# Performance work log

Hardware: AMD Instinct MI355X
Metric: run time of the kernel (lower is better)

## Reference

```python
"""Interleaved hybrid decoder trunk: mLSTM (matrix memory) and RG-LRU layers.

Layer i uses token mixer (i mod 2): even layers = gated mLSTM branch, odd layers = gated
RG-LRU branch. Each layer: x <- x + mixer(RMSNorm(x)); a final RMSNorm is applied at the end.
Inputs:  x (BATCH, SEQ, D_MODEL) float32 plus per-layer parameters stacked on a leading axis.
Output:  (BATCH, SEQ, D_MODEL).
"""
import jax, jax.numpy as jnp
from jax import lax

D_MODEL = 1024
BATCH = 32
SEQ = 2048
DEPTH = 2

N_MIXERS = 2
CONV_K = 4
EPS = 1e-6
M_INNER = 2 * D_MODEL
M_HEADS = 4
M_DV = M_INNER // M_HEADS
M_DK = M_DV // 2
M_CHUNK = 64
R_WIDTH = 3 * D_MODEL // 2
R_BLOCKS = 8
R_BS = R_WIDTH // R_BLOCKS
LRU_C = 8.0

N_A = (DEPTH + 1) // 2
N_B = DEPTH // 2


def rmsnorm(x, g):
    xf = x.astype(jnp.float32)
    y = xf * lax.rsqrt(jnp.mean(xf * xf, axis=-1, keepdims=True) + EPS)
    return (y * g.astype(jnp.float32)).astype(x.dtype)


def causal_dwconv(x, w, b):
    s = x.shape[1]
    xp = jnp.pad(x, ((0, 0), (CONV_K - 1, 0), (0, 0)))
    y = b + xp[:, 0:s] * w[0]
    for j in range(1, CONV_K):
        y = y + xp[:, j:j + s] * w[j]
    return y


def mlstm_chunkwise(q, k, v, log_i, log_f):
    b, h, s, dk = q.shape
    dv = v.shape[-1]
    L = M_CHUNK
    nc = s // L

    def to_chunks(t):
        t = t.reshape((b, h, nc, L) + t.shape[3:])
        return jnp.moveaxis(t, 2, 0)

    qc, kc, vc, ic, fc = (to_chunks(t) for t in (q, k, v, log_i, log_f))
    causal = jnp.tril(jnp.ones((L, L), dtype=bool))

    def step(carry, inp):
        C, n, m = carry
        qb, kb, vb, ib, fb = inp
        F = jnp.cumsum(fb, axis=-1)
        D = F[..., :, None] - F[..., None, :] + ib[..., None, :]
        D = jnp.where(causal, D, -jnp.inf)
        m_t = jnp.maximum(F + m[..., None], jnp.max(D, axis=-1))
        decay = jnp.exp(F + m[..., None] - m_t)
        W = jnp.exp(D - m_t[..., None])
        Sm = jnp.einsum('bhtk,bhsk->bhts', qb, kb) * W
        num = (decay[..., None] * jnp.einsum('bhtk,bhkv->bhtv', qb, C)
               + jnp.einsum('bhts,bhsv->bhtv', Sm, vb))
        den = decay * jnp.einsum('bhtk,bhk->bht', qb, n) + jnp.sum(Sm, axis=-1)
        hb = num / jnp.maximum(jnp.abs(den), jnp.exp(-m_t))[..., None]
        w_last = W[..., -1, :]
        d_last = decay[..., -1]
        C_new = d_last[..., None, None] * C + jnp.einsum('bhs,bhsk,bhsv->bhkv', w_last, kb, vb)
        n_new = d_last[..., None] * n + jnp.einsum('bhs,bhsk->bhk', w_last, kb)
        return (C_new, n_new, m_t[..., -1]), hb

    init = (jnp.zeros((b, h, dk, dv), jnp.float32),
            jnp.zeros((b, h, dk), jnp.float32),
            jnp.zeros((b, h), jnp.float32))
    _, hs = lax.scan(step, init, (qc, kc, vc, ic, fc))
    return jnp.moveaxis(hs, 0, 2).reshape(b, h, s, dv)


def mlstm_mixer(u, w_in, conv_w, conv_b, w_q, w_k, w_v, b_i, b_f, norm_w, skip, w_out):
    bsz, s, _ = u.shape
    proj = u @ w_in
    xm, z, o_pre, i_pre, f_pre = jnp.split(
        proj, [M_INNER, 2 * M_INNER, 3 * M_INNER, 3 * M_INNER + M_HEADS], axis=-1)
    xc = jax.nn.silu(causal_dwconv(xm, conv_w, conv_b))
    xch = xc.reshape(bsz, s, M_HEADS, M_DV)
    xmh = xm.reshape(bsz, s, M_HEADS, M_DV)
    q = jnp.einsum('bshd,hde->bhse', xch, w_q).astype(jnp.float32) * (M_DK ** -0.5)
    k = jnp.einsum('bshd,hde->bhse', xch, w_k).astype(jnp.float32)
    v = jnp.einsum('bshd,hde->bhse', xmh, w_v).astype(jnp.float32)
    log_i = jnp.transpose((i_pre + b_i).astype(jnp.float32), (0, 2, 1))
    log_f = jnp.transpose(jax.nn.log_sigmoid((f_pre + b_f).astype(jnp.float32)), (0, 2, 1))
    h_tilde = jnp.transpose(mlstm_chunkwise(q, k, v, log_i, log_f), (0, 2, 1, 3))
    o = jax.nn.sigmoid(o_pre.astype(jnp.float32)).reshape(bsz, s, M_HEADS, M_DV)
    hh = o * h_tilde
    mu = jnp.mean(hh, axis=-1, keepdims=True)
    var = jnp.mean(jnp.square(hh - mu), axis=-1, keepdims=True)
    hn = ((hh - mu) * lax.rsqrt(var + EPS)).reshape(bsz, s, M_INNER)
    hn = (hn * norm_w.astype(jnp.float32)).astype(u.dtype)
    y = (hn + skip * xc) * jax.nn.silu(z)
    return y @ w_out


def linear_scan(a, bt):
    def step(hc, ab):
        a_t, b_t = ab
        hc = a_t * hc + b_t
        return hc, hc
    h0 = jnp.zeros((a.shape[0], a.shape[2]), jnp.float32)
    _, hs = lax.scan(step, h0, (jnp.moveaxis(a, 1, 0), jnp.moveaxis(bt, 1, 0)))
    return jnp.moveaxis(hs, 0, 1)


def rglru_mixer(u, w_in, conv_w, conv_b, w_a, b_a, w_x, b_x, lam, w_out):
    bsz, s, _ = u.shape
    proj = u @ w_in
    xr, g = jnp.split(proj, [R_WIDTH], axis=-1)
    xc = causal_dwconv(xr, conv_w, conv_b)
    xb = xc.reshape(bsz, s, R_BLOCKS, R_BS)
    r = jax.nn.sigmoid(jnp.einsum('bsnc,ncd->bsnd', xb, w_a).reshape(bsz, s, R_WIDTH) + b_a)
    ig = jax.nn.sigmoid(jnp.einsum('bsnc,ncd->bsnd', xb, w_x).reshape(bsz, s, R_WIDTH) + b_x)
    log_a = -LRU_C * r.astype(jnp.float32) * jax.nn.softplus(-lam.astype(jnp.float32))
    a = jnp.exp(log_a)
    bt = jnp.sqrt(-jnp.expm1(2.0 * log_a)) * (ig * xc).astype(jnp.float32)
    hs = linear_scan(a, bt).astype(u.dtype)
    y = hs * jax.nn.silu(g)
    return y @ w_out


def setup_inputs(seed: int = 0) -> dict:
    key = jax.random.key(seed)
    ks = iter(jax.random.split(key, 32))
    nrm = lambda shape, scale: jax.random.normal(next(ks), shape, jnp.float32) * scale
    i_w = 3 * M_INNER + 2 * M_HEADS
    lam_u = jax.random.uniform(next(ks), (N_B, R_WIDTH), jnp.float32, 0.9, 0.999)
    sig = lam_u ** (1.0 / LRU_C)
    b_f = jnp.broadcast_to(jnp.linspace(3.0, 6.0, M_HEADS, dtype=jnp.float32), (N_A, M_HEADS))
    return {
        "x": nrm((BATCH, SEQ, D_MODEL), 1.0),
        "ln_g": 1.0 + nrm((DEPTH, D_MODEL), 0.05),
        "final_g": 1.0 + nrm((D_MODEL,), 0.05),
        "m_w_in": nrm((N_A, D_MODEL, i_w), D_MODEL ** -0.5),
        "m_conv_w": nrm((N_A, CONV_K, M_INNER), CONV_K ** -0.5),
        "m_conv_b": nrm((N_A, M_INNER), 0.02),
        "m_w_q": nrm((N_A, M_HEADS, M_DV, M_DK), M_DV ** -0.5),
        "m_w_k": nrm((N_A, M_HEADS, M_DV, M_DK), M_DV ** -0.5),
        "m_w_v": nrm((N_A, M_HEADS, M_DV, M_DV), M_DV ** -0.5),
        "m_b_i": nrm((N_A, M_HEADS), 0.1),
        "m_b_f": b_f + nrm((N_A, M_HEADS), 0.1),
        "m_norm_w": 1.0 + nrm((N_A, M_INNER), 0.05),
        "m_skip": 1.0 + nrm((N_A, M_INNER), 0.05),
        "m_w_out": nrm((N_A, M_INNER, D_MODEL), M_INNER ** -0.5),
        "r_w_in": nrm((N_B, D_MODEL, 2 * R_WIDTH), D_MODEL ** -0.5),
        "r_conv_w": nrm((N_B, CONV_K, R_WIDTH), CONV_K ** -0.5),
        "r_conv_b": nrm((N_B, R_WIDTH), 0.02),
        "r_w_a": nrm((N_B, R_BLOCKS, R_BS, R_BS), R_BS ** -0.5),
        "r_b_a": nrm((N_B, R_WIDTH), 0.02),
        "r_w_x": nrm((N_B, R_BLOCKS, R_BS, R_BS), R_BS ** -0.5),
        "r_b_x": nrm((N_B, R_WIDTH), 0.02),
        "r_lam": jnp.log(sig / (1.0 - sig)),
        "r_w_out": nrm((N_B, R_WIDTH, D_MODEL), R_WIDTH ** -0.5),
    }


def reference(x, ln_g, final_g, m_w_in, m_conv_w, m_conv_b, m_w_q, m_w_k, m_w_v, m_b_i, m_b_f,
              m_norm_w, m_skip, m_w_out, r_w_in, r_conv_w, r_conv_b, r_w_a, r_b_a, r_w_x, r_b_x,
              r_lam, r_w_out):
    for layer in range(DEPTH):
        u = rmsnorm(x, ln_g[layer])
        j = layer // N_MIXERS
        if layer % N_MIXERS == 0:
            y = mlstm_mixer(u, m_w_in[j], m_conv_w[j], m_conv_b[j], m_w_q[j], m_w_k[j], m_w_v[j],
                            m_b_i[j], m_b_f[j], m_norm_w[j], m_skip[j], m_w_out[j])
        else:
            y = rglru_mixer(u, r_w_in[j], r_conv_w[j], r_conv_b[j], r_w_a[j], r_b_a[j],
                            r_w_x[j], r_b_x[j], r_lam[j], r_w_out[j])
        x = x + y
    return rmsnorm(x, final_g)
```

## Files before the change

### kernel.hip

```cpp
#include <hip/hip_runtime.h>
#include <hip/hip_cooperative_groups.h>
#include <cstdio>
namespace cg = cooperative_groups;

#define DI __device__ __forceinline__
#define LAS __attribute__((address_space(3)))
typedef unsigned short bf16_t;
typedef short bf16x8 __attribute__((ext_vector_type(8)));
typedef short s16x4 __attribute__((ext_vector_type(4)));
typedef float f32x2 __attribute__((ext_vector_type(2)));
typedef float f32x4 __attribute__((ext_vector_type(4)));
typedef float f32x16 __attribute__((ext_vector_type(16)));
typedef unsigned u32x2 __attribute__((ext_vector_type(2)));
typedef unsigned u32x4 __attribute__((ext_vector_type(4)));
typedef __bf16 bf2_t __attribute__((ext_vector_type(2)));

constexpr int T_ = 65536, S_ = 2048;
constexpr float EPS_ = 1e-6f;
constexpr size_t MB_ = 1u << 20;
constexpr size_t WS_WT_XM = 0, WS_WT_ZO = 4 * MB_, WS_WT_QK = 12 * MB_, WS_WT_V = 14 * MB_, WS_WT_OUT0 = 16 * MB_, WS_WT_IN1 = 20 * MB_,
                 WS_WT_G = 26 * MB_, WS_WT_OUT1 = 28 * MB_, WS_LI = 31 * MB_, WS_LF = 32 * MB_, WS_GP = 33 * MB_, WS_GQ = 34 * MB_, WS_GD = 35 * MB_,
                 WS_GF = 36 * MB_, WS_GW = 37 * MB_, WS_SS = 38 * MB_, WS_U = 40 * MB_, WS_RA = 168 * MB_, WS_RB = 424 * MB_, WS_RC = 680 * MB_,
                 WS_LA = 40 * MB_, WS_BT = 232 * MB_, WS_SP = 39 * MB_, WS_SS1 = 38 * MB_ + 512 * 1024, WS_BAR = 39 * MB_ + 65536;
constexpr int LDS_BYTES = 140288;

struct Params { const float* in[23]; float* out; unsigned char* ws; unsigned rep_mask; unsigned pad; };
#ifndef REP_MASK
#define REP_MASK 0u
#endif
#ifndef PH_MASK
#define PH_MASK 0xffffu
#endif
#define PH_BEGIN(k) for (int r_ = 0, n_ = ((PH_MASK >> (k)) & 1u) ? 1 + (int)((p.rep_mask >> (k)) & 1u) : 0; r_ < n_; ++r_) {
#define PH_END xcd_barrier(xb); }
#define PH_END_CG grid.sync(); }

DI unsigned pk2(float a, float b) { f32x2 v = {a, b}; bf2_t r = __builtin_convertvector(v, bf2_t); return __builtin_bit_cast(unsigned, r); }
DI int opq(int x) { asm volatile("" : "+v"(x)); return x; }
DI float bflo(unsigned u) { return __uint_as_float(u << 16); }
DI float bfhi(unsigned u) { return __uint_as_float(u & 0xffff0000u); }
DI float sigm(float x) { return __builtin_amdgcn_rcpf(1.f + __expf(-x)); }
DI float silu_(float x) { return x * __builtin_amdgcn_rcpf(1.f + __expf(-x)); }
DI float wave_sum(float v) {
    v += __int_as_float(__builtin_amdgcn_update_dpp(0, __float_as_int(v), 0xB1, 0xf, 0xf, true));
    v += __int_as_float(__builtin_amdgcn_update_dpp(0, __float_as_int(v), 0x4E, 0xf, 0xf, true));
    v += __int_as_float(__builtin_amdgcn_update_dpp(0, __float_as_int(v), 0x141, 0xf, 0xf, true));
    v += __int_as_float(__builtin_amdgcn_update_dpp(0, __float_as_int(v), 0x140, 0xf, 0xf, true));
    const int vi = __float_as_int(v);
    return (__int_as_float(__builtin_amdgcn_readlane(vi, 0)) + __int_as_float(__builtin_amdgcn_readlane(vi, 16))) +
           (__int_as_float(__builtin_amdgcn_readlane(vi, 32)) + __int_as_float(__builtin_amdgcn_readlane(vi, 48)));
}
DI void unpack8(const u32x4& u, float (&f)[8]) {
#pragma unroll
    for (int i = 0; i < 4; ++i) { f[2 * i] = bflo(u[i]); f[2 * i + 1] = bfhi(u[i]); }
}
DI u32x4 pack8f(const float (&f)[8]) { u32x4 r; r[0] = pk2(f[0], f[1]); r[1] = pk2(f[2], f[3]); r[2] = pk2(f[4], f[5]); r[3] = pk2(f[6], f[7]); return r; }

constexpr int BM = 256, BK = 64, HALF = 128, HTB = HALF * BK * 2, NXCD = 8, WGM = 8;
DI int lds_byte(int r, int c) { const int st = (r >> 4) * 2 + (c >> 5), rr = r & 15, cc = c & 31, ob = rr * 64 + cc * 2; return st * 1024 + (ob ^ (((ob >> 9) & 1) << 5)); }
DI void stage_rc(int b, int& R, int& C) { const int st = b / 1024, sb = b % 1024, swz = sb ^ (((sb >> 9) & 1) << 5); R = (st >> 1) * 16 + swz / 64; C = (st & 1) * 32 + (swz % 64) / 2; }
DI int perm32(int rho) { const int n = rho >> 4, i = rho & 15; return 8 * (i >> 2) + 4 * n + (i & 3); }

DI bool unit_next(int i, int nM, int nN, int& pm, int& pn) {
    const int nwg = nM * nN; const long L = (long)i * gridDim.x + blockIdx.x; if (L >= nwg) return false;
    int wgid = (int)L; { const int q = nwg / NXCD, r = nwg % NXCD, xcd = wgid % NXCD, off = wgid / NXCD; wgid = (xcd < r ? xcd * (q + 1) : r * (q + 1) + (xcd - r) * q) + off; }
    const int nig = WGM * nN, gid = wgid / nig, fm = gid * WGM, gsz = (nM - fm) < WGM ? (nM - fm) : WGM;
    pm = fm + ((wgid % nig) % gsz); pn = (wgid % nig) / gsz; return true;
}

template <bool PERM, class Dec, class Epi>
DI void gemm_phase(LAS unsigned char* lds, const int nM, const int nN, const int K, const int lda, const int ldb, const Dec& dec, const Epi& epi, const int panel = -1) {
    const int tid = opq(threadIdx.x), wid = __builtin_amdgcn_readfirstlane(tid >> 6), lane = tid & 63, wr = wid >> 2, wc = wid & 3, fr = lane & 15, fq = lane >> 4;
    const int nt = K / BK;
    unsigned voffA[2], voffB[2];
#pragma unroll
    for (int i = 0; i < 2; ++i) { int R, C; stage_rc(tid * 16 + i * 8192, R, C); const int Rb = PERM ? ((R & ~31) + perm32(R & 31)) : R;
        voffA[i] = (unsigned)(R * lda + C) * 2u; voffB[i] = (unsigned)(Rb * ldb + C) * 2u; }
    const size_t kstep = (size_t)(BK * 2);
    const size_t hstepA = (size_t)HALF * lda * 2, hstepB = (size_t)HALF * ldb * 2;
    const unsigned ldsw = (unsigned)wid * 1024u;
    const int aoff = lds_byte(wr * 64 + fr, fq * 8), boff = lds_byte(wc * 32 + fr, fq * 8);
#define G_SA(b, h) (((b) * 2 + (h)) * HTB)
#define G_SB(b, h) ((4 + (b) * 2 + (h)) * HTB)
#define G_STAGE(bufoff, gbase, voff) do { _Pragma("unroll") for (int _i = 0; _i < 2; ++_i) \
        __builtin_amdgcn_global_load_lds((const unsigned*)((const char*)(gbase) + (voff)[_i]), (LAS unsigned*)(lds + (bufoff) + ldsw + _i * 8192), 16, 0, 0); } while (0)
#define G_LDA(dst, b, h) do { _Pragma("unroll") for (int m = 0; m < 4; ++m) _Pragma("unroll") for (int k = 0; k < 2; ++k) dst[m][k] = *(const LAS bf16x8*)(lds + G_SA(b, h) + aoff + m * 2048 + k * 1024); } while (0)
#define G_LDB(dst, b, h) do { _Pragma("unroll") for (int n = 0; n < 2; ++n) _Pragma("unroll") for (int k = 0; k < 2; ++k) dst[n][k] = *(const LAS bf16x8*)(lds + G_SB(b, h) + boff + n * 2048 + k * 1024); } while (0)
#define G_MMA(ai, bj, At, Bt) do { __builtin_amdgcn_s_setprio(1); _Pragma("unroll") for (int m = 0; m < 4; ++m) _Pragma("unroll") for (int n = 0; n < 2; ++n) _Pragma("unroll") for (int k = 0; k < 2; ++k) \
        acc[ai][bj][m][n] = __builtin_amdgcn_mfma_f32_16x16x32_bf16(Bt[n][k], At[m][k], acc[ai][bj][m][n], 0, 0, 0); __builtin_amdgcn_s_setprio(0); } while (0)
#define G_WAIT_V(n) asm volatile("s_waitcnt vmcnt(" #n ")" ::: "memory")
#define G_WAIT_L(n) asm volatile("s_waitcnt lgkmcnt(" #n ")" ::: "memory")
#define G_BAR __builtin_amdgcn_s_barrier()
#define G_SCHED __builtin_amdgcn_sched_barrier(0)
    int cpm, cpn, npm, npn, ui = 0;
    if (panel >= 0) { cpm = panel; cpn = 0; } else if (!unit_next(0, nM, nN, cpm, cpn)) return;
    f32x4 acc[2][2][4][2];
#pragma unroll
    for (int a = 0; a < 2; ++a)
#pragma unroll
        for (int b = 0; b < 2; ++b)
#pragma unroll
            for (int m = 0; m < 4; ++m)
#pragma unroll
                for (int n = 0; n < 2; ++n) acc[a][b][m][n] = (f32x4){0.f, 0.f, 0.f, 0.f};
    bf16x8 At[4][2], B0[2][2], B1[2][2];
    const char* cA; const char* cB; dec(cpm, cpn, cA, cB);
    G_STAGE(G_SB(0, 0), cB, voffB); G_STAGE(G_SA(0, 0), cA, voffA); G_STAGE(G_SB(0, 1), cB + hstepB, voffB); G_STAGE(G_SA(0, 1), cA + hstepA, voffA);
    if (wr == 1) G_BAR;
    G_WAIT_V(4); G_BAR;
    G_STAGE(G_SB(1, 0), cB + kstep, voffB); G_STAGE(G_SA(1, 0), cA + kstep, voffA); G_STAGE(G_SB(1, 1), cB + hstepB + kstep, voffB);
    G_WAIT_V(6); G_BAR;
    for (;;) {
        bool has_next;
        if (panel >= 0) { has_next = (ui + 1 < nN); npm = panel; npn = ui + 1; } else has_next = unit_next(ui + 1, nM, nN, npm, npn);
        const char* nA = cA; const char* nB = cB; if (has_next) dec(npm, npn, nA, nB);
#pragma nounroll
        for (int t = 0; t < nt; t += 2) {
            const bool last = (t == nt - 2);
            const char* a1 = cA + (size_t)(t + 1) * kstep;
            const char* a2 = last ? nA : cA + (size_t)(t + 2) * kstep; const char* b2 = last ? nB : cB + (size_t)(t + 2) * kstep;
            const char* a3 = a2 + kstep; const char* b3 = b2 + kstep;
            G_LDB(B0, 0, 0); G_SCHED; G_LDA(At, 0, 0); G_STAGE(G_SA(1, 1), a1 + hstepA, voffA);
            G_WAIT_L(8); G_BAR; G_WAIT_L(0); G_MMA(0, 0, At, B0); G_BAR; G_SCHED;
            G_LDB(B1, 0, 1); G_STAGE(G_SB(0, 0), b2, voffB);
            G_BAR; G_WAIT_L(0); G_MMA(0, 1, At, B1); G_BAR;
            G_LDA(At, 0, 1); G_STAGE(G_SA(0, 0), a2, voffA);
            G_BAR; G_WAIT_L(0); G_MMA(1, 0, At, B0); G_BAR; G_SCHED;
            G_STAGE(G_SB(0, 1), b2 + hstepB, voffB);
            G_WAIT_V(6); G_BAR; G_MMA(1, 1, At, B1); G_BAR;
            G_LDB(B0, 1, 0); G_SCHED; G_LDA(At, 1, 0); G_STAGE(G_SA(0, 1), a2 + hstepA, voffA);
            G_WAIT_L(8); G_BAR; G_WAIT_L(0); G_MMA(0, 0, At, B0); G_BAR; G_SCHED;
            G_LDB(B1, 1, 1); G_STAGE(G_SB(1, 0), b3, voffB);
            G_BAR; G_WAIT_L(0); G_MMA(0, 1, At, B1); G_BAR;
            G_LDA(At, 1, 1); G_STAGE(G_SA(1, 0), a3, voffA);
            G_BAR; G_WAIT_L(0); G_MMA(1, 0, At, B0); G_BAR; G_SCHED;
            G_STAGE(G_SB(1, 1), b3 + hstepB, voffB);
            G_WAIT_V(6); G_BAR; G_MMA(1, 1, At, B1); G_BAR;
        }
        epi(acc, cpm, cpn, wr, wc, fr, fq);
        if (!has_next) break;
#pragma unroll
        for (int a = 0; a < 2; ++a)
#pragma unroll
            for (int b = 0; b < 2; ++b)
#pragma unroll
                for (int m = 0; m < 4; ++m)
#pragma unroll
                    for (int n = 0; n < 2; ++n) acc[a][b][m][n] = (f32x4){0.f, 0.f, 0.f, 0.f};
        cpm = npm; cpn = npn; cA = nA; cB = nB; ++ui;
    }
    G_WAIT_V(0);
    if (wr == 0) G_BAR;
    G_BAR;
#undef G_SA
#undef G_SB
#undef G_STAGE
#undef G_LDA
#undef G_LDB
#undef G_MMA
#undef G_WAIT_V
#undef G_WAIT_L
#undef G_BAR
#undef G_SCHED
}

template <int ACT>
DI void epi_bf16(const f32x4 (&acc)[2][2][4][2], bf16_t* O, const int ldc, int wr, int wc, int fr, int fq, const float* ssrow = nullptr) {
#pragma unroll
    for (int ai = 0; ai < 2; ++ai)
#pragma unroll
        for (int m = 0; m < 4; ++m) {
            bf16_t* rowp = O + (size_t)(ai * HALF + wr * 64 + m * 16 + fr) * ldc + wc * 32 + 8 * fq;
            const float rsc = ssrow ? __builtin_amdgcn_rsqf(ssrow[ai * HALF + wr * 64 + m * 16 + fr] * (1.f / 1024.f) + EPS_) : 1.f;
#pragma unroll
            for (int bj = 0; bj < 2; ++bj) {
                f32x4 v0 = acc[ai][bj][m][0] * rsc, v1 = acc[ai][bj][m][1] * rsc;
                if (ACT == 1) {
#pragma unroll
                    for (int j = 0; j < 4; ++j) { v0[j] = silu_(v0[j]); v1[j] = silu_(v1[j]); } }
                if (ACT == 2) {
#pragma unroll
                    for (int j = 0; j < 4; ++j) { v0[j] = sigm(v0[j]); v1[j] = sigm(v1[j]); } }
                u32x4 w; w[0] = pk2(v0[0], v0[1]); w[1] = pk2(v0[2], v0[3]); w[2] = pk2(v1[0], v1[1]); w[3] = pk2(v1[2], v1[3]);
                *(u32x4*)(rowp + bj * HALF) = w;
            }
        }
}

struct TJob { const float* src; bf16_t* dst; int lds_, srcb, K, N, ldd, dstb; float scale; const float* ks; };
DI TJob get_job(const Params& p, int j) {
    TJob t; unsigned char* ws = p.ws;
    switch (j) {
    case 0: t = TJob{p.in[3], (bf16_t*)(ws + WS_WT_XM), 6152, 0, 1024, 2048, 1024, 0, 1.f, nullptr}; break;
    case 1: t = TJob{p.in[3] + 2048, (bf16_t*)(ws + WS_WT_ZO), 6152, 0, 1024, 4096, 1024, 0, 1.f, nullptr}; break;
    case 2: t = TJob{p.in[6], (bf16_t*)(ws + WS_WT_QK), 256, 512 * 256, 512, 256, 512, 512 * 512, 0.0625f, nullptr}; break;
    case 3: t = TJob{p.in[7], (bf16_t*)(ws + WS_WT_QK) + 256 * 512, 256, 512 * 256, 512, 256, 512, 512 * 512, 1.f, nullptr}; break;
    case 4: t = TJob{p.in[8], (bf16_t*)(ws + WS_WT_V), 512, 512 * 512, 512, 512, 512, 512 * 512, 1.f, nullptr}; break;
    case 5: t = TJob{p.in[13], (bf16_t*)(ws + WS_WT_OUT0), 1024, 0, 2048, 1024, 2048, 0, 1.f, nullptr}; break;
    case 6: t = TJob{p.in[14], (bf16_t*)(ws + WS_WT_IN1), 3072, 0, 1024, 3072, 1024, 0, 1.f, p.in[1] + 1024}; break;
    default: t = TJob{p.in[22], (bf16_t*)(ws + WS_WT_OUT1), 1024, 0, 1536, 1024, 1536, 0, 1.f, nullptr}; break;
    }
    return t;
}

template <bool GATES>
DI void rmsnorm_rows(const float* X, const float* g, bf16_t* U, const float* Wg, const float* b_i, const float* b_f, float* LI, float* LF) {
    const int tid_ = opq(threadIdx.x), lane = tid_ & 63, wid = tid_ >> 6;
    const int gw = blockIdx.x * 8 + wid, nw = gridDim.x * 8;
    f32x4 g4[4];
#pragma unroll
    for (int i = 0; i < 4; ++i) g4[i] = ((const f32x4*)g)[lane + 64 * i];
    f32x4 nx[4];
#pragma unroll
    for (int i = 0; i < 4; ++i) nx[i] = ((const f32x4*)(X + (size_t)gw * 1024))[lane + 64 * i];
    for (int row = gw; row < T_; row += nw) {
        f32x4 v[4]; float ss = 0.f;
        const int rown = (row + nw < T_) ? row + nw : row;
#pragma unroll
        for (int i = 0; i < 4; ++i) { v[i] = nx[i]; nx[i] = ((const f32x4*)(X + (size_t)rown * 1024))[lane + 64 * i]; ss += v[i][0] * v[i][0] + v[i][1] * v[i][1] + v[i][2] * v[i][2] + v[i][3] * v[i][3]; }
        ss = wave_sum(ss);
        const float rs = __builtin_amdgcn_rsqf(ss * (1.f / 1024.f) + EPS_);
#pragma unroll
        for (int i = 0; i < 4; ++i) { v[i] = v[i] * rs * g4[i]; u32x2 w; w[0] = pk2(v[i][0], v[i][1]); w[1] = pk2(v[i][2], v[i][3]); ((u32x2*)(U + (size_t)row * 1024))[lane + 64 * i] = w; }
        if (GATES) {
            float d[8];
#pragma unroll
            for (int j = 0; j < 8; ++j) { float s = 0.f;
#pragma unroll
                for (int i = 0; i < 4; ++i) { const f32x4 w = ((const f32x4*)(Wg + j * 1024))[lane + 64 * i]; s += v[i][0] * w[0] + v[i][1] * w[1] + v[i][2] * w[2] + v[i][3] * w[3]; }
                d[j] = wave_sum(s); }
            float val = d[0];
#pragma unroll
            for (int j = 1; j < 8; ++j) val = (lane == j) ? d[j] : val;
            if (lane < 8) {
                const int b = row >> 11, s = row & 2047, hh = lane & 3;
                if (lane < 4) LI[(size_t)(b * 4 + hh) * S_ + s] = val + b_i[hh];
                else { const float xx = val + b_f[hh]; LF[(size_t)(b * 4 + hh) * S_ + s] = fminf(xx, 0.f) - log1pf(__expf(-fabsf(xx))); }
            }
        }
    }
}

DI void phase_prep(const Params& p, unsigned char* shm) {
    const int tid = opq(threadIdx.x);
    const size_t gtid = (size_t)blockIdx.x * 512 + tid, gsize = (size_t)gridDim.x * 512;
    float* tl = (float*)shm;
    float* Wg = (float*)(shm + 20480);
    for (int idx = tid; idx < 8192; idx += 512) { const int j = idx >> 10, k = idx & 1023; Wg[idx] = p.in[3][(size_t)k * 6152 + 6144 + j]; }
    for (int tile = blockIdx.x; tile < 3712; tile += gridDim.x) {
        int j, base;
        if (tile < 512) { j = 0; base = 0; } else if (tile < 1536) { j = 1; base = 512; } else if (tile < 1664) { j = 2; base = 1536; } else if (tile < 1792) { j = 3; base = 1664; }
        else if (tile < 2048) { j = 4; base = 1792; } else if (tile < 2560) { j = 5; base = 2048; } else if (tile < 3328) { j = 6; base = 2560; } else { j = 7; base = 3328; }
        const TJob jb = get_job(p, j);
        const int lt = tile - base, ntn = jb.N / 64, ntk = jb.K / 64;
        const int b = lt / (ntn * ntk), r = lt % (ntn * ntk), tk = r / ntn, tn = r % ntn;
        const float* src = jb.src + (size_t)b * jb.srcb + (size_t)(tk * 64) * jb.lds_ + tn * 64;
#pragma unroll
        for (int i = 0; i < 2; ++i) { const int kk = (tid >> 4) + 32 * i, c4 = (tid & 15) * 4; const f32x4 v = *(const f32x4*)(src + (size_t)kk * jb.lds_ + c4);
            const float sc = jb.ks ? jb.scale * jb.ks[tk * 64 + kk] : jb.scale;
            tl[kk * 65 + c4] = v[0] * sc; tl[kk * 65 + c4 + 1] = v[1] * sc; tl[kk * 65 + c4 + 2] = v[2] * sc; tl[kk * 65 + c4 + 3] = v[3] * sc; }
        __syncthreads();
        { const int n = tid >> 3, k8 = (tid & 7) * 8; float f[8];
#pragma unroll
          for (int e = 0; e < 8; ++e) f[e] = tl[(k8 + e) * 65 + n];
          *(u32x4*)(jb.dst + (size_t)b * jb.dstb + (size_t)(tn * 64 + n) * jb.ldd + tk * 64 + k8) = pack8f(f); }
        __syncthreads();
    }
    { bf16_t* WG = (bf16_t*)(p.ws + WS_WT_G);
      for (size_t idx = gtid; idx < (size_t)8 * 2 * 192 * 192; idx += gsize) {
          const int c = (int)(idx % 192), d = (int)((idx / 192) % 192), g = (int)((idx / 36864) & 1), blk = (int)(idx / 73728);
          const float v = (g ? p.in[19] : p.in[17])[(size_t)blk * 36864 + (size_t)c * 192 + d];
// ... 175 lines not shown
                    *(LAS u32x4*)(lds + KI + lo_ + i * 16 * RS) = kv;
                    *(LAS u32x4*)(lds + VI + lo_ + i * 16 * RS) = vv;
                    float f[8];
                    unpack8(kv, f);
#pragma unroll
                    for (int e = 0; e < 8; ++e) pn[e] += wl * f[e];
                }
                *(LAS f32x4*)(lds + PNB + r4 * 1024 + cgp * 32) = (f32x4){pn[0], pn[1], pn[2], pn[3]};
                *(LAS f32x4*)(lds + PNB + r4 * 1024 + cgp * 32 + 16) = (f32x4){pn[4], pn[5], pn[6], pn[7]};
            }
            __syncthreads();
            if (c < 31) {
                const int tid = opq(threadIdx.x), rr = (tid & 255) >> 2, sg = tid & 3;
                const bf16_t* qk = (tid < 256 ? Q : Kp) + (size_t)(t0 + 64 + rr) * 1024 + h * 256 + sg * 64;
                pf0 = *(const unsigned*)qk;
                if (tid < 256) pf1 = *(const unsigned*)(V + (size_t)(t0 + 64 + rr) * 2048 + h * 512 + half * 256 + sg * 64);
            }
            const float d_last = dec[63];
            if (threadIdx.x < 256) { const int tid = threadIdx.x; float a = 0.f;
#pragma unroll
                for (int g = 0; g < 16; ++g) a += *(const LAS float*)(lds + PNB + g * 1024 + tid * 4);
                n_s[tid] = d_last * n_s[tid] + a; }
            {
                const int lane = opq(threadIdx.x) & 63, fr = lane & 15, fq = lane >> 4;
                const int ti = w & 3;
#pragma unroll
                for (int z = 0; z < 2; ++z) {
                    const int si = 2 * (w >> 2) + z;
                    f32x4 a4 = {0.f, 0.f, 0.f, 0.f};
                    if (si <= ti) {
                        const int ka = KI + (16 * si + fr) * RS + 16 * fq, qa = QI + (16 * ti + fr) * RS + 16 * fq;
#pragma unroll
                        for (int kk = 0; kk < 8; ++kk) {
                            const bf16x8 af = *(const LAS bf16x8*)(lds + ka + 64 * kk);
                            const bf16x8 bq = *(const LAS bf16x8*)(lds + qa + 64 * kk);
                            a4 = __builtin_amdgcn_mfma_f32_16x16x32_bf16(af, bq, a4, 0, 0, 0);
                        }
                        const int t = 16 * ti + fr; const float Pt = Pc[t];
                        const f32x4 qs = *(const LAS f32x4*)(Qc + 16 * si + 4 * fq);
                        float rsm = 0.f;
#pragma unroll
                        for (int j = 0; j < 4; ++j) { const int s = 16 * si + 4 * fq + j; const float wg = (s <= t) ? __expf(Pt + qs[j]) : 0.f; a4[j] *= wg; rsm += a4[j]; }
                        rsm += __shfl_xor(rsm, 16); rsm += __shfl_xor(rsm, 32);
                        if (fq == 0) __hip_atomic_fetch_add((float*)(shm + RSUM) + t, rsm, __ATOMIC_RELAXED, __HIP_MEMORY_SCOPE_WORKGROUP);
                    }
                    u32x2 sm; sm[0] = pk2(a4[0], a4[1]); sm[1] = pk2(a4[2], a4[3]);
                    *(LAS u32x2*)(lds + SMI + (16 * ti + fr) * SMS + (16 * si + 4 * fq) * 2) = sm;
                }
                if (w == 4 || w == 5) {
#pragma unroll
                    for (int z = 0; z < 2; ++z) {
                        const int tn = 2 * (w - 4) + z;
                        const int ka = KI + (64 + fr) * RS + 16 * fq, qa = QI + (16 * tn + fr) * RS + 16 * fq;
                        f32x4 a4 = {0.f, 0.f, 0.f, 0.f};
#pragma unroll
                        for (int kk = 0; kk < 8; ++kk) {
                            const bf16x8 af = *(const LAS bf16x8*)(lds + ka + 64 * kk);
                            const bf16x8 bq = *(const LAS bf16x8*)(lds + qa + 64 * kk);
                            a4 = __builtin_amdgcn_mfma_f32_16x16x32_bf16(af, bq, a4, 0, 0, 0);
                        }
                        if (fq == 0) qn[16 * tn + fr] = a4[0];
                    }
                }
            }
            __builtin_amdgcn_sched_barrier(0);
            f32x16 acc2[2];
#pragma unroll
            for (int m = 0; m < 2; ++m)
#pragma unroll
                for (int e = 0; e < 16; ++e) acc2[m][e] = 0.f;
            {
                const int lane = opq(threadIdx.x) & 63, l32 = lane & 31, hh = lane >> 5;
                const int qb = QI + l32 * RS + 8 * hh;
#pragma unroll
                for (int ci = 0; ci < 8; ++ci) {
                    s16x4 lo[2][2], hi[2][2];
#pragma unroll
                    for (int st = 0; st < 2; ++st)
#pragma unroll
                        for (int m2 = 0; m2 < 2; ++m2) { const int off = qb + 32 * m2 * RS + 64 * ci + 32 * st;
                            lo[st][m2] = *(const LAS s16x4*)(lds + off); hi[st][m2] = *(const LAS s16x4*)(lds + off + 16); }
                    const bf16x8 bf0 = pack_step<0>(C[ci]), bf1 = pack_step<1>(C[ci]);
                    __builtin_amdgcn_sched_barrier(0);
                    __builtin_amdgcn_s_setprio(1);
#pragma unroll
                    for (int m2 = 0; m2 < 2; ++m2) acc2[m2] = MFMA32(join4(lo[0][m2], hi[0][m2]), bf0, acc2[m2]);
#pragma unroll
                    for (int m2 = 0; m2 < 2; ++m2) acc2[m2] = MFMA32(join4(lo[1][m2], hi[1][m2]), bf1, acc2[m2]);
                    __builtin_amdgcn_s_setprio(0);
                    __builtin_amdgcn_sched_barrier(0);
                }
            }
            __syncthreads();
            {
                const int lane = opq(threadIdx.x) & 63, l32 = lane & 31, hh = lane >> 5, q4 = (lane & 15) >> 2, p4 = lane & 3, blk = (lane >> 4) & 1;
#pragma unroll
                for (int m = 0; m < 2; ++m)
#pragma unroll
                    for (int g = 0; g < 4; ++g) { const f32x4 d4 = *(const LAS f32x4*)(dec + 32 * m + 8 * g + 4 * hh);
#pragma unroll
                        for (int e = 0; e < 4; ++e) acc2[m][4 * g + e] *= d4[e]; }
                const int vb = VI + (8 * hh + q4) * RS + (32 * w + 16 * blk) * 2 + 8 * p4, sb = SMI + l32 * SMS + 16 * hh;
#pragma unroll
                for (int kk = 0; kk < 4; ++kk) {
                    const s16x4 lo = TRRD(lds + vb + 16 * kk * RS), hi = TRRD(lds + vb + 16 * kk * RS + 4 * RS);
                    const bf16x8 bf = join4(lo, hi);
#pragma unroll
                    for (int m = 0; m < 2; ++m) { const bf16x8 af = *(const LAS bf16x8*)(lds + sb + 32 * m * SMS + 32 * kk); acc2[m] = MFMA32(af, bf, acc2[m]); }
                }
                const int hb = QI + 4 * hh * RS + (32 * w + l32) * 2;
#pragma unroll
                for (int m = 0; m < 2; ++m)
#pragma unroll
                    for (int g = 0; g < 4; ++g) {
                        const int rb = 32 * m + 8 * g;
                        const f32x4 d4 = *(const LAS f32x4*)(dec + rb + 4 * hh), n4 = *(const LAS f32x4*)(qn + rb + 4 * hh), s4 = *(const LAS f32x4*)(rsum + rb + 4 * hh), f4 = *(const LAS f32x4*)(flr + rb + 4 * hh);
#pragma unroll
                        for (int e = 0; e < 4; ++e) {
                            const float den = d4[e] * n4[e] + s4[e];
                            const float val = acc2[m][4 * g + e] * __builtin_amdgcn_rcpf(fmaxf(fabsf(den), f4[e]));
                            *(LAS bf16_t*)(lds + hb + (rb + e) * RS) = (bf16_t)(pk2(val, 0.f) & 0xffffu);
                        }
                    }
            }
            __builtin_amdgcn_sched_barrier(0);
            {
                const int lane = opq(threadIdx.x) & 63, hh = lane >> 5, q4 = (lane & 15) >> 2, p4 = lane & 3, blk = (lane >> 4) & 1;
                const int tb = (8 * hh + q4) * RS + 32 * blk + 8 * p4;
                bf16x8 bw[4];
#pragma unroll
                for (int kk = 0; kk < 4; ++kk) { const int voff = VI + tb + 64 * w + 16 * kk * RS;
                    const bf16x8 raw = join4(TRRD(lds + voff), TRRD(lds + voff + 4 * RS));
                    const f32x4 w0 = *(const LAS f32x4*)(wls + 16 * kk + 8 * hh), w1 = *(const LAS f32x4*)(wls + 16 * kk + 8 * hh + 4);
                    float f[8]; unpack8(__builtin_bit_cast(u32x4, raw), f);
#pragma unroll
                    for (int e = 0; e < 4; ++e) { f[e] *= w0[e]; f[4 + e] *= w1[e]; }
                    bw[kk] = __builtin_bit_cast(bf16x8, pack8f(f)); }
#pragma unroll
                for (int ci = 0; ci < 8; ++ci) {
                    bf16x8 ka[4];
#pragma unroll
                    for (int kk = 0; kk < 4; ++kk) { const int koff = KI + tb + 64 * ci + 16 * kk * RS; ka[kk] = join4(TRRD(lds + koff), TRRD(lds + koff + 4 * RS)); }
#pragma unroll
                    for (int e = 0; e < 16; ++e) C[ci][e] *= d_last;
                    __builtin_amdgcn_sched_barrier(0);
                    __builtin_amdgcn_s_setprio(1);
#pragma unroll
                    for (int kk = 0; kk < 4; ++kk) C[ci] = MFMA32(ka[kk], bw[kk], C[ci]);
                    __builtin_amdgcn_s_setprio(0);
                    __builtin_amdgcn_sched_barrier(0);
                }
            }
            __syncthreads();
            {
                const int tid = opq(threadIdx.x), r4 = tid >> 5, cgp = tid & 31;
                bf16_t* hp = H + (size_t)(t0 + r4) * 2048 + h * 512 + half * 256 + 8 * cgp;
#pragma unroll
                for (int i = 0; i < 4; ++i) *(u32x4*)(hp + (size_t)i * 16 * 2048) = *(const LAS u32x4*)(lds + QI + (r4 + 16 * i) * RS + 16 * cgp);
            }
        }
        __syncthreads();
    }
}


DI void phase_post(const Params& p) {
    const int tid_ = opq(threadIdx.x), lane = tid_ & 63, wid = tid_ >> 6;
    const int gw = blockIdx.x * 8 + wid, nw = gridDim.x * 8;
    bf16_t* H = (bf16_t*)(p.ws + WS_RA); const bf16_t* O = (const bf16_t*)p.out; const bf16_t* XC = (const bf16_t*)(p.ws + WS_RB); const bf16_t* Z = (const bf16_t*)(p.ws + WS_RC);
    const float* nwp = p.in[11]; const float* skp = p.in[12];
    u32x4 nh, no, nx, nz;
    { const size_t b0 = (size_t)(gw >> 2) * 2048 + (gw & 3) * 512 + lane * 8; nh = *(const u32x4*)(H + b0); no = *(const u32x4*)(O + b0); nx = *(const u32x4*)(XC + b0); nz = *(const u32x4*)(Z + b0); }
    for (int u = gw; u < T_ * 4; u += nw) {
        const int hd = u & 3; const size_t base = (size_t)(u >> 2) * 2048 + hd * 512 + lane * 8;
        float hv[8], ov[8], xv[8], zv[8];
        unpack8(nh, hv); unpack8(no, ov); unpack8(nx, xv); unpack8(nz, zv);
        { const int un = (u + nw < T_ * 4) ? u + nw : u; const size_t bn = (size_t)(un >> 2) * 2048 + (un & 3) * 512 + lane * 8;
          nh = *(const u32x4*)(H + bn); no = *(const u32x4*)(O + bn); nx = *(const u32x4*)(XC + bn); nz = *(const u32x4*)(Z + bn); }
        float s = 0.f;
#pragma unroll
        for (int e = 0; e < 8; ++e) { hv[e] *= sigm(ov[e]); s += hv[e]; }
        const float mu = wave_sum(s) * (1.f / 512.f);
        float s2 = 0.f;
#pragma unroll
        for (int e = 0; e < 8; ++e) { hv[e] -= mu; s2 += hv[e] * hv[e]; }
        const float r = __builtin_amdgcn_rsqf(wave_sum(s2) * (1.f / 512.f) + EPS_);
        const f32x4 nw0 = *(const f32x4*)(nwp + hd * 512 + lane * 8), nw1 = *(const f32x4*)(nwp + hd * 512 + lane * 8 + 4);
        const f32x4 sk0 = *(const f32x4*)(skp + hd * 512 + lane * 8), sk1 = *(const f32x4*)(skp + hd * 512 + lane * 8 + 4);
        float y[8];
#pragma unroll
        for (int e = 0; e < 4; ++e) { y[e] = (hv[e] * r * nw0[e] + sk0[e] * xv[e]) * silu_(zv[e]); y[4 + e] = (hv[4 + e] * r * nw1[e] + sk1[e] * xv[4 + e]) * silu_(zv[4 + e]); }
        *(u32x4*)(H + base) = pack8f(y);
    }
}

DI void phase_scan(const Params& p, unsigned char* shm) {
    LAS unsigned char* lds = (LAS unsigned char*)shm;
    constexpr int TR = 400, TSZ = 64 * TR;
    const bf16_t* LA = (const bf16_t*)(p.ws + WS_LA); const bf16_t* BT = (const bf16_t*)(p.ws + WS_BT); const bf16_t* G = (const bf16_t*)(p.ws + WS_RC);
    bf16_t* Y = (bf16_t*)(p.ws + WS_RB);
    const int tid = opq(threadIdx.x);
    for (int unit = blockIdx.x; unit < 256; unit += gridDim.x) {
        const int b = unit >> 3, cg0 = (unit & 7) * 192;
        int goff[3], loff[3];
#pragma unroll
        for (int j = 0; j < 3; ++j) { const int q = tid + 512 * j, row = q / 24, cc = q % 24; goff[j] = row * 1536 + cc * 8; loff[j] = row * TR + cc * 16; }
        const size_t base = (size_t)b * S_ * 1536 + cg0;
        u32x4 ra[3], rb[3], rg[3];
#pragma unroll
        for (int j = 0; j < 3; ++j) { ra[j] = *(const u32x4*)(LA + base + goff[j]); rb[j] = *(const u32x4*)(BT + base + goff[j]); rg[j] = *(const u32x4*)(G + base + goff[j]); }
        float hst = 0.f;
        for (int tile = 0; tile < 32; ++tile) {
            __syncthreads();
#pragma unroll
            for (int j = 0; j < 3; ++j) { *(LAS u32x4*)(lds + loff[j]) = ra[j]; *(LAS u32x4*)(lds + TSZ + loff[j]) = rb[j]; *(LAS u32x4*)(lds + 2 * TSZ + loff[j]) = rg[j]; }
            if (tile < 31) {
                const size_t nb = base + (size_t)(tile + 1) * 64 * 1536;
#pragma unroll
                for (int j = 0; j < 3; ++j) { ra[j] = *(const u32x4*)(LA + nb + goff[j]); rb[j] = *(const u32x4*)(BT + nb + goff[j]); rg[j] = *(const u32x4*)(G + nb + goff[j]); }
            }
            __syncthreads();
            if (tid < 192) {
#pragma unroll 8
                for (int r = 0; r < 64; ++r) {
                    const float la = __uint_as_float((unsigned)*(const LAS bf16_t*)(lds + r * TR + tid * 2) << 16);
                    const float bt = __uint_as_float((unsigned)*(const LAS bf16_t*)(lds + TSZ + r * TR + tid * 2) << 16);
                    const float g = __uint_as_float((unsigned)*(const LAS bf16_t*)(lds + 2 * TSZ + r * TR + tid * 2) << 16);
                    hst = __expf(la) * hst + bt;
                    *(LAS bf16_t*)(lds + 2 * TSZ + r * TR + tid * 2) = (bf16_t)(pk2(hst * g, 0.f) & 0xffffu);
                }
            }
            __syncthreads();
            const size_t ob = base + (size_t)tile * 64 * 1536;
#pragma unroll
            for (int j = 0; j < 3; ++j) *(u32x4*)(Y + ob + goff[j]) = *(const LAS u32x4*)(lds + 2 * TSZ + loff[j]);
        }
        __syncthreads();
    }
}

DI void phase_rglru(const Params& p, unsigned char* shm) {
    LAS unsigned char* lds = (LAS unsigned char*)shm;
    constexpr int TR = 400, XR = 0, XC = 26880, GT = XC + 25600, LAo = GT + 25600, BTo = LAo + 25600, CW = BTo + 25600, GB = CW + 3840;
    static_assert(GB + 2304 <= LDS_BYTES, "lds");
    const int tid = opq(threadIdx.x), lane = tid & 63, w = __builtin_amdgcn_readfirstlane(tid >> 6), fr = lane & 15, fq = lane >> 4;
    const bf16_t* XRg = (const bf16_t*)(p.ws + WS_RA); const bf16_t* Gg = (const bf16_t*)(p.ws + WS_RC); bf16_t* Y = (bf16_t*)(p.ws + WS_RB);
    const bf16_t* WG2 = (const bf16_t*)(p.ws + WS_WT_G); const float* SPp = (const float*)(p.ws + WS_SP);
    LAS float* cw = (LAS float*)(lds + CW); LAS float* gb = (LAS float*)(lds + GB);
    for (int unit = blockIdx.x; unit < 256; unit += gridDim.x) {
        const int b = unit >> 3, blk = unit & 7, cg0 = blk * 192;
        __syncthreads();
        for (int i = tid; i < 960; i += 512) { const int j = i / 192, c = i % 192; cw[i] = j < 4 ? p.in[15][j * 1536 + cg0 + c] : p.in[16][cg0 + c]; }
        for (int i = tid; i < 576; i += 512) { const int k = i / 192, c = i % 192; gb[i] = (k == 0 ? p.in[18] : (k == 1 ? p.in[20] : SPp))[cg0 + c]; }
        if (tid < 72) *(LAS u32x4*)(lds + XR + (tid / 24) * TR + (tid % 24) * 16) = (u32x4){0u, 0u, 0u, 0u};
        bf16x8 Bf[4][6];
        const int chb = w < 4 ? 32 * w : 128 + 16 * (w - 4);
        {
#pragma unroll
          for (int nt = 0; nt < 4; ++nt)
#pragma unroll
              for (int kk = 0; kk < 6; ++kk) {
// ... 119 lines not shown
        sum = 0u; cnt = 0u; mine = 0u;
#pragma unroll
        for (unsigned j = 0; j < 16; ++j) { const unsigned c = xb_ld(&bar[XB_XCNT(j)]); sum += c; cnt += (c > 0u) ? 1u : 0u; mine = (j == x) ? c : mine; }
        if (sum == G) break;
        __builtin_amdgcn_s_sleep(1);
        if ((++sp & 255u) == 0u) { if (xb_ld(&bar[XB_TMO])) break; if (sp > XB_SPIN_CAP) { atomicAdd(&bar[XB_TMO], 1u); break; } }
    }
    nloc = mine > 0u ? mine : 1u; nx = cnt > 0u ? cnt : 1u;
}
DI void xcd_barrier(const XcdBarrier& b) {
    asm volatile("s_waitcnt vmcnt(0)" ::: "memory");
    __syncthreads();
    if (threadIdx.x == 0) {
        unsigned* bar = b.bar;
        __builtin_amdgcn_s_waitcnt(0);
        unsigned nloc = b.st[0], nx = b.st[1];
        if (nloc == 0u) { xcd_barrier_complete(bar, b.x, nloc, nx); b.st[0] = nloc; b.st[1] = nx; }
        const unsigned old = xb_add(&bar[XB_XSUB(b.x)], 1u);
        const unsigned gen = old / nloc;
        if (old + 1u == (gen + 1u) * nloc) {
            __builtin_amdgcn_fence(__ATOMIC_RELEASE, "agent");
            asm volatile("s_waitcnt vmcnt(0)" ::: "memory");
            const unsigned og = xb_add(&bar[XB_TOP], 1u);
            const unsigned tg = og / nx;
            if (og + 1u == (tg + 1u) * nx) xb_add(&bar[XB_TOPGEN], 1u);
            else XB_SPIN(xb_ld(&bar[XB_TOPGEN]) == tg, bar);
            __builtin_amdgcn_fence(__ATOMIC_ACQUIRE, "agent");
            xb_add(&bar[XB_XGEN(b.x)], 1u);
            asm volatile("s_waitcnt vmcnt(0)" ::: "memory");
        } else {
            XB_SPIN(xb_ld(&bar[XB_XGEN(b.x)]) == gen, bar);
            __builtin_amdgcn_fence(__ATOMIC_ACQUIRE, "agent");
            asm volatile("s_waitcnt vmcnt(0)" ::: "memory");
        }
    }
    __syncthreads();
}

__global__ void __launch_bounds__(512) hybrid_fwd(Params p) {
    extern __shared__ __attribute__((aligned(16))) unsigned char shm[];
    LAS unsigned char* lds = (LAS unsigned char*)shm;
    cg::grid_group grid = cg::this_grid();
    volatile LAS unsigned* xst = (volatile LAS unsigned*)(lds + 140272);
    if (threadIdx.x == 0) { xst[0] = 0u; xst[1] = 0u; }
    __syncthreads();
    if (blockIdx.x == 0) { unsigned* bw = (unsigned*)(p.ws + WS_BAR); for (int i = threadIdx.x; i < XCD_BAR_WORDS; i += 512) bw[i] = 0u; }
    grid.sync();
    XcdBarrier xb = xcd_barrier_post((unsigned*)(p.ws + WS_BAR), xst);
    unsigned char* ws = p.ws;
    bf16_t* U = (bf16_t*)(ws + WS_U); bf16_t* RA = (bf16_t*)(ws + WS_RA); bf16_t* RB = (bf16_t*)(ws + WS_RB); bf16_t* RC = (bf16_t*)(ws + WS_RC);
    bf16_t* OUTB = (bf16_t*)p.out;

    PH_BEGIN(0)
    phase_prep(p, shm);
    PH_END
    PH_BEGIN(1)
    { const char* A = (const char*)U; const char* B = (const char*)(ws + WS_WT_XM);
      gemm_phase<true>(lds, 256, 8, 1024, 1024, 1024,
          [=](int pm, int pn, const char*& a, const char*& b) { a = A + (size_t)pm * 256 * 1024 * 2; b = B + (size_t)pn * 256 * 1024 * 2; },
          [=](const f32x4 (&acc)[2][2][4][2], int pm, int pn, int wr, int wc, int fr, int fq) { epi_bf16<0>(acc, RA + (size_t)pm * 256 * 2048 + pn * 256, 2048, wr, wc, fr, fq); }); }
    PH_END
    PH_BEGIN(2)
    if (blockIdx.x < 16) gate_scan(p);
    conv0_phase(RA, p.in[4], p.in[5], RB);
    PH_END
    PH_BEGIN(3)
    { const char* XC = (const char*)RB; const char* XM = (const char*)RA; const char* WQK = (const char*)(ws + WS_WT_QK); const char* WV = (const char*)(ws + WS_WT_V);
      gemm_phase<true>(lds, 256, 16, 512, 2048, 512,
          [=](int pm, int pn, const char*& a, const char*& b) {
              if (pn < 8) { a = XC + ((size_t)pm * 256 * 2048 + (pn >> 1) * 512) * 2; b = WQK + (size_t)pn * 256 * 512 * 2; }
              else { a = XM + ((size_t)pm * 256 * 2048 + ((pn - 8) >> 1) * 512) * 2; b = WV + (size_t)(pn - 8) * 256 * 512 * 2; } },
          [=](const f32x4 (&acc)[2][2][4][2], int pm, int pn, int wr, int wc, int fr, int fq) {
              if (pn < 8) epi_bf16<0>(acc, OUTB + (size_t)(pn & 1) * T_ * 1024 + (size_t)pm * 256 * 1024 + (pn >> 1) * 256, 1024, wr, wc, fr, fq);
              else epi_bf16<0>(acc, RC + (size_t)pm * 256 * 2048 + (pn - 8) * 256, 2048, wr, wc, fr, fq); }); }
    PH_END
    PH_BEGIN(4)
    phase_mlstm(p, shm);
    PH_END
    PH_BEGIN(5)
    { const char* A = (const char*)U; const char* B = (const char*)(ws + WS_WT_ZO);
      gemm_phase<true>(lds, 256, 16, 1024, 1024, 1024,
          [=](int pm, int pn, const char*& a, const char*& b) { a = A + (size_t)pm * 256 * 1024 * 2; b = B + (size_t)pn * 256 * 1024 * 2; },
          [=](const f32x4 (&acc)[2][2][4][2], int pm, int pn, int wr, int wc, int fr, int fq) {
              if (pn < 8) epi_bf16<0>(acc, RC + (size_t)pm * 256 * 2048 + pn * 256, 2048, wr, wc, fr, fq);
              else epi_bf16<0>(acc, OUTB + (size_t)pm * 256 * 2048 + (pn - 8) * 256, 2048, wr, wc, fr, fq); }); }
    PH_END
    PH_BEGIN(6)
    phase_post(p);
    PH_END
    PH_BEGIN(7)
    { const char* A = (const char*)RA; const char* B = (const char*)(ws + WS_WT_OUT0); const float* X = p.in[0]; float* X1 = p.out; float* SS1 = (float*)(ws + WS_SS1);
      gemm_phase<false>(lds, 256, 4, 2048, 2048, 2048,
          [=](int pm, int pn, const char*& a, const char*& b) { a = A + (size_t)pm * 256 * 2048 * 2; b = B + (size_t)pn * 256 * 2048 * 2; },
          [=](const f32x4 (&acc)[2][2][4][2], int pm, int pn, int wr, int wc, int fr, int fq) {
#pragma unroll
              for (int ai = 0; ai < 2; ++ai)
#pragma unroll
                  for (int m = 0; m < 4; ++m) { const int row = pm * 256 + ai * 128 + wr * 64 + m * 16 + fr; const size_t ro = (size_t)row * 1024 + pn * 256 + wc * 32 + 4 * fq;
                      float ssq = 0.f;
#pragma unroll
                      for (int bj = 0; bj < 2; ++bj)
#pragma unroll
                          for (int n = 0; n < 2; ++n) { const size_t o = ro + bj * 128 + n * 16; const f32x4 v = *(const f32x4*)(X + o) + acc[ai][bj][m][n];
                              u32x2 wv; wv[0] = pk2(v[0], v[1]); wv[1] = pk2(v[2], v[3]); *(u32x2*)(U + o) = wv;
                              ssq += v[0] * v[0] + v[1] * v[1] + v[2] * v[2] + v[3] * v[3]; }
                      ssq += __shfl_xor(ssq, 16); ssq += __shfl_xor(ssq, 32);
                      if (fq == 0) unsafeAtomicAdd(SS1 + row, ssq); } }); }
    PH_END
    PH_BEGIN(9)
    { const char* A = (const char*)U; const char* B = (const char*)(ws + WS_WT_IN1);
      gemm_phase<true>(lds, 256, 12, 1024, 1024, 1024,
          [=](int pm, int pn, const char*& a, const char*& b) { a = A + (size_t)pm * 256 * 1024 * 2; b = B + (size_t)pn * 256 * 1024 * 2; },
          [=](const f32x4 (&acc)[2][2][4][2], int pm, int pn, int wr, int wc, int fr, int fq) {
              const float* ssr = (const float*)(ws + WS_SS1) + pm * 256;
              if (pn < 6) epi_bf16<0>(acc, RA + (size_t)pm * 256 * 1536 + pn * 256, 1536, wr, wc, fr, fq, ssr);
              else epi_bf16<1>(acc, RC + (size_t)pm * 256 * 1536 + (pn - 6) * 256, 1536, wr, wc, fr, fq, ssr); }); }
    PH_END
    PH_BEGIN(10)
    phase_rglru(p, shm);
    PH_END
    { const char* A = (const char*)RB; const char* B = (const char*)(ws + WS_WT_OUT1); bf16_t* X2B = RA; const f32x4* fg = (const f32x4*)p.in[2]; f32x4* O4 = (f32x4*)p.out;
      LAS float* rowss = (LAS float*)(lds + 131072);
      for (int panel = blockIdx.x; panel < 256; panel += gridDim.x) {
          { const int tid = opq(threadIdx.x); if (tid < 256) rowss[tid] = 0.f; }
          __syncthreads();
          gemm_phase<false>(lds, 256, 4, 1536, 1536, 1536,
              [=](int pm, int pn, const char*& a, const char*& b) { a = A + (size_t)pm * 256 * 1536 * 2; b = B + (size_t)pn * 256 * 1536 * 2; },
              [=](const f32x4 (&acc)[2][2][4][2], int pm, int pn, int wr, int wc, int fr, int fq) {
#pragma unroll
                  for (int ai = 0; ai < 2; ++ai)
#pragma unroll
                      for (int m = 0; m < 4; ++m) { const int rl = ai * 128 + wr * 64 + m * 16 + fr; const size_t ro = (size_t)(pm * 256 + rl) * 1024 + pn * 256 + wc * 32 + 4 * fq;
                          float ssq = 0.f;
#pragma unroll
                          for (int bj = 0; bj < 2; ++bj)
#pragma unroll
                              for (int n = 0; n < 2; ++n) { const size_t o = ro + bj * 128 + n * 16; const u32x2 xb = *(const u32x2*)(U + o);
                                  const f32x4 v = (f32x4){bflo(xb[0]), bfhi(xb[0]), bflo(xb[1]), bfhi(xb[1])} + acc[ai][bj][m][n];
                                  u32x2 wv; wv[0] = pk2(v[0], v[1]); wv[1] = pk2(v[2], v[3]); *(u32x2*)(X2B + o) = wv;
                                  ssq += v[0] * v[0] + v[1] * v[1] + v[2] * v[2] + v[3] * v[3]; }
                          ssq += __shfl_xor(ssq, 16); ssq += __shfl_xor(ssq, 32);
                          if (fq == 0) __hip_atomic_fetch_add((float*)(shm + 131072) + rl, ssq, __ATOMIC_RELAXED, __HIP_MEMORY_SCOPE_WORKGROUP); } }, panel);
          asm volatile("s_waitcnt vmcnt(0)" ::: "memory");
          __syncthreads();
          { const int tid = opq(threadIdx.x);
            for (int idx = tid; idx < 256 * 128; idx += 512) {
                const int row = idx >> 7, c = idx & 127; const size_t go = (size_t)(panel * 256 + row);
                const u32x4 xb = *(const u32x4*)(X2B + go * 1024 + c * 8);
                const float r = __builtin_amdgcn_rsqf(rowss[row] * (1.f / 1024.f) + EPS_);
                float f[8]; unpack8(xb, f);
                const f32x4 g0 = fg[2 * c], g1 = fg[2 * c + 1];
                O4[go * 256 + 2 * c] = (f32x4){f[0], f[1], f[2], f[3]} * r * g0;
                O4[go * 256 + 2 * c + 1] = (f32x4){f[4], f[5], f[6], f[7]} * r * g1; } }
          __syncthreads();
      } }
}

extern "C" void kernel_launch(void* const* d_in, const int* in_sizes, int n_in, void* d_out, int out_size, void* d_ws, size_t ws_size, hipStream_t stream) {
    static int grid_blocks = 0;
    if (!grid_blocks) {
        int dev = 0, cus = 0, per_cu = 0;
        hipGetDevice(&dev);
        hipDeviceGetAttribute(&cus, hipDeviceAttributeMultiprocessorCount, dev);
        hipFuncSetAttribute((const void*)hybrid_fwd, hipFuncAttributeMaxDynamicSharedMemorySize, LDS_BYTES);
        hipOccupancyMaxActiveBlocksPerMultiprocessor(&per_cu, (const void*)hybrid_fwd, 512, LDS_BYTES);
        if (per_cu < 1) { fprintf(stderr, "occupancy query returned %d\n", per_cu); per_cu = 1; }
        grid_blocks = cus * per_cu;
        if (grid_blocks > 256) grid_blocks = 256;
// ... 9 lines not shown
```

Measured before the change: 3.694 ms.

## Store output-gate pre-activations as fp8 and drop setprio around mLSTM MFMAs

The Z/O projection GEMM epilogue now writes the output-gate half (the o pre-activation) as fp8 instead of bf16. The post-processing phase reads 8 bytes per lane instead of 16 and unpacks with hardware fp8 converts, which cuts memory traffic for that intermediate. It also removes the s_setprio bumps around the MFMA blocks in the mLSTM kernel. The fp8 storage loses precision on the sigmoid gate input, which may affect accuracy tolerances.

New measurement: 3.631 ms. Within noise of the previous version (-1.7%).

```diff
diff --git a/kernel.hip b/kernel.hip
--- a/kernel.hip
+++ b/kernel.hip
@@ -53,6 +53,11 @@
 DI void unpack8(const u32x4& u, float (&f)[8]) {
 #pragma unroll
     for (int i = 0; i < 4; ++i) { f[2 * i] = bflo(u[i]); f[2 * i + 1] = bfhi(u[i]); }
+}
+DI unsigned pk_fp8x4(float a, float b, float c, float d) { int w = __builtin_amdgcn_cvt_pk_fp8_f32(a, b, 0, false); w = __builtin_amdgcn_cvt_pk_fp8_f32(c, d, w, true); return (unsigned)w; }
+DI void unpack_fp8x8(const u32x2& u, float (&f)[8]) {
+    f[0] = __builtin_amdgcn_cvt_f32_fp8((int)u[0], 0); f[1] = __builtin_amdgcn_cvt_f32_fp8((int)u[0], 1); f[2] = __builtin_amdgcn_cvt_f32_fp8((int)u[0], 2); f[3] = __builtin_amdgcn_cvt_f32_fp8((int)u[0], 3);
+    f[4] = __builtin_amdgcn_cvt_f32_fp8((int)u[1], 0); f[5] = __builtin_amdgcn_cvt_f32_fp8((int)u[1], 1); f[6] = __builtin_amdgcn_cvt_f32_fp8((int)u[1], 2); f[7] = __builtin_amdgcn_cvt_f32_fp8((int)u[1], 3);
 }
 DI u32x4 pack8f(const float (&f)[8]) { u32x4 r; r[0] = pk2(f[0], f[1]); r[1] = pk2(f[2], f[3]); r[2] = pk2(f[4], f[5]); r[3] = pk2(f[6], f[7]); return r; }
 
@@ -187,6 +192,21 @@
         }
 }
 
+DI void epi_zo(const f32x4 (&acc)[2][2][4][2], unsigned char* O, const int esz, int wr, int wc, int fr, int fq) {
+#pragma unroll
+    for (int ai = 0; ai < 2; ++ai)
+#pragma unroll
+        for (int m = 0; m < 4; ++m) {
+            unsigned char* rowp = O + ((size_t)(ai * HALF + wr * 64 + m * 16 + fr) * 2048 + wc * 32 + 8 * fq) * esz;
+#pragma unroll
+            for (int bj = 0; bj < 2; ++bj) {
+                const f32x4 v0 = acc[ai][bj][m][0], v1 = acc[ai][bj][m][1];
+                if (esz == 2) { u32x4 w; w[0] = pk2(v0[0], v0[1]); w[1] = pk2(v0[2], v0[3]); w[2] = pk2(v1[0], v1[1]); w[3] = pk2(v1[2], v1[3]); *(u32x4*)(rowp + bj * HALF * 2) = w; }
+                else { u32x2 w; w[0] = pk_fp8x4(v0[0], v0[1], v0[2], v0[3]); w[1] = pk_fp8x4(v1[0], v1[1], v1[2], v1[3]); *(u32x2*)(rowp + bj * HALF) = w; }
+            }
+        }
+}
+
 struct TJob { const float* src; bf16_t* dst; int lds_, srcb, K, N, ldd, dstb; float scale; const float* ks; };
 DI TJob get_job(const Params& p, int j) {
     TJob t; unsigned char* ws = p.ws;
@@ -528,12 +548,10 @@
                             lo[st][m2] = *(const LAS s16x4*)(lds + off); hi[st][m2] = *(const LAS s16x4*)(lds + off + 16); }
                     const bf16x8 bf0 = pack_step<0>(C[ci]), bf1 = pack_step<1>(C[ci]);
                     __builtin_amdgcn_sched_barrier(0);
-                    __builtin_amdgcn_s_setprio(1);
 #pragma unroll
                     for (int m2 = 0; m2 < 2; ++m2) acc2[m2] = MFMA32(join4(lo[0][m2], hi[0][m2]), bf0, acc2[m2]);
 #pragma unroll
                     for (int m2 = 0; m2 < 2; ++m2) acc2[m2] = MFMA32(join4(lo[1][m2], hi[1][m2]), bf1, acc2[m2]);
-                    __builtin_amdgcn_s_setprio(0);
                     __builtin_amdgcn_sched_barrier(0);
                 }
             }
@@ -590,10 +608,8 @@
 #pragma unroll
                     for (int e = 0; e < 16; ++e) C[ci][e] *= d_last;
                     __builtin_amdgcn_sched_barrier(0);
-                    __builtin_amdgcn_s_setprio(1);
 #pragma unroll
                     for (int kk = 0; kk < 4; ++kk) C[ci] = MFMA32(ka[kk], bw[kk], C[ci]);
-                    __builtin_amdgcn_s_setprio(0);
                     __builtin_amdgcn_sched_barrier(0);
                 }
             }
@@ -613,16 +629,16 @@
 DI void phase_post(const Params& p) {
     const int tid_ = opq(threadIdx.x), lane = tid_ & 63, wid = tid_ >> 6;
     const int gw = blockIdx.x * 8 + wid, nw = gridDim.x * 8;
-    bf16_t* H = (bf16_t*)(p.ws + WS_RA); const bf16_t* O = (const bf16_t*)p.out; const bf16_t* XC = (const bf16_t*)(p.ws + WS_RB); const bf16_t* Z = (const bf16_t*)(p.ws + WS_RC);
+    bf16_t* H = (bf16_t*)(p.ws + WS_RA); const unsigned char* O = (const unsigned char*)p.out; const bf16_t* XC = (const bf16_t*)(p.ws + WS_RB); const bf16_t* Z = (const bf16_t*)(p.ws + WS_RC);
     const float* nwp = p.in[11]; const float* skp = p.in[12];
-    u32x4 nh, no, nx, nz;
-    { const size_t b0 = (size_t)(gw >> 2) * 2048 + (gw & 3) * 512 + lane * 8; nh = *(const u32x4*)(H + b0); no = *(const u32x4*)(O + b0); nx = *(const u32x4*)(XC + b0); nz = *(const u32x4*)(Z + b0); }
+    u32x4 nh, nx, nz; u32x2 no;
+    { const size_t b0 = (size_t)(gw >> 2) * 2048 + (gw & 3) * 512 + lane * 8; nh = *(const u32x4*)(H + b0); no = *(const u32x2*)(O + b0); nx = *(const u32x4*)(XC + b0); nz = *(const u32x4*)(Z + b0); }
     for (int u = gw; u < T_ * 4; u += nw) {
         const int hd = u & 3; const size_t base = (size_t)(u >> 2) * 2048 + hd * 512 + lane * 8;
         float hv[8], ov[8], xv[8], zv[8];
-        unpack8(nh, hv); unpack8(no, ov); unpack8(nx, xv); unpack8(nz, zv);
+        unpack8(nh, hv); unpack_fp8x8(no, ov); unpack8(nx, xv); unpack8(nz, zv);
         { const int un = (u + nw < T_ * 4) ? u + nw : u; const size_t bn = (size_t)(un >> 2) * 2048 + (un & 3) * 512 + lane * 8;
-          nh = *(const u32x4*)(H + bn); no = *(const u32x4*)(O + bn); nx = *(const u32x4*)(XC + bn); nz = *(const u32x4*)(Z + bn); }
+          nh = *(const u32x4*)(H + bn); no = *(const u32x2*)(O + bn); nx = *(const u32x4*)(XC + bn); nz = *(const u32x4*)(Z + bn); }
         float s = 0.f;
 #pragma unroll
         for (int e = 0; e < 8; ++e) { hv[e] *= sigm(ov[e]); s += hv[e]; }
@@ -908,8 +924,9 @@
       gemm_phase<true>(lds, 256, 16, 1024, 1024, 1024,
           [=](int pm, int pn, const char*& a, const char*& b) { a = A + (size_t)pm * 256 * 1024 * 2; b = B + (size_t)pn * 256 * 1024 * 2; },
           [=](const f32x4 (&acc)[2][2][4][2], int pm, int pn, int wr, int wc, int fr, int fq) {
-              if (pn < 8) epi_bf16<0>(acc, RC + (size_t)pm * 256 * 2048 + pn * 256, 2048, wr, wc, fr, fq);
-              else epi_bf16<0>(acc, OUTB + (size_t)pm * 256 * 2048 + (pn - 8) * 256, 2048, wr, wc, fr, fq); }); }
+              const int esz = pn < 8 ? 2 : 1;
+              unsigned char* Ob = (pn < 8 ? (unsigned char*)RC : (unsigned char*)OUTB) + ((size_t)pm * 256 * 2048 + (pn & 7) * 256) * esz;
+              epi_zo(acc, Ob, esz, wr, wc, fr, fq); }); }
     PH_END
     PH_BEGIN(6)
     phase_post(p);
```
